# Optimization experiments

Measured on AMD Instinct MI355X. Metric: run time of the kernel, lower is better.

Reference implementation:

```python
"""Two-layer hybrid decoder trunk with parallel head groups (Hymba-style).

Each layer (sandwich RMSNorm around every sub-layer):
  x += 0.5 * post1(SwiGLU_1(pre1(x)))                      # macaron half-step FFN
  x +=       post2(W_out . concat[gn(A), gn(B), gn(C)])     # parallel token mixers on pre2(x)
  x += 0.5 * post3(SwiGLU_2(pre3(x)))                      # macaron half-step FFN
A = Griffin RG-LRU group, B = sliding-window GQA with attention sinks (NoPE),
C = Conformer convolution group. One combined input projection W_in feeds all
groups; one output projection W_out merges them.
Input x: (BATCH, SEQ, D_MODEL) float32. Output: (BATCH, SEQ, D_MODEL).
"""
import math
import jax, jax.numpy as jnp
from jax import lax

D_MODEL = 1024
BATCH = 8
SEQ = 4096
DEPTH = 2

D_FF = 2816
HEAD_DIM = 64
W_A = 256
A_BLOCKS = 4
A_BLOCK_W = W_A // A_BLOCKS
LRU_C = 8.0
LRU_CONV = 4
N_Q_HEADS = 8
N_KV_HEADS = 2
W_B = N_Q_HEADS * HEAD_DIM
WINDOW = 128
BLK = 128
W_C = 256
C_CONV = 31
D_MIX = W_A + W_B + W_C
OFF_LRU_X = 0
OFF_LRU_GATE = OFF_LRU_X + W_A
OFF_Q = OFF_LRU_GATE + W_A
OFF_K = OFF_Q + W_B
OFF_V = OFF_K + N_KV_HEADS * HEAD_DIM
OFF_GLU = OFF_V + N_KV_HEADS * HEAD_DIM
D_IN_PROJ = OFF_GLU + 2 * W_C
NORM_EPS = 1e-6
LN_EPS = 1e-5
NEG_BIG = -1e30


def rms_norm(x, g):
    xf = x.astype(jnp.float32)
    y = xf * lax.rsqrt(jnp.mean(xf * xf, axis=-1, keepdims=True) + NORM_EPS)
    return (y * g.astype(jnp.float32)).astype(x.dtype)


def layer_norm(x, g, b):
    xf = x.astype(jnp.float32)
    mu = jnp.mean(xf, axis=-1, keepdims=True)
    xc = xf - mu
    var = jnp.mean(xc * xc, axis=-1, keepdims=True)
    y = xc * lax.rsqrt(var + LN_EPS) * g.astype(jnp.float32) + b.astype(jnp.float32)
    return y.astype(x.dtype)


def swiglu(x, w_gu, w_down):
    g, u = jnp.split(x @ w_gu, 2, axis=-1)
    return (jax.nn.silu(g) * u) @ w_down


def causal_depthwise_conv(x, w, b):
    k = w.shape[0]
    y = lax.conv_general_dilated(
        x, w[:, None, :], window_strides=(1,), padding=[(k - 1, 0)],
        dimension_numbers=("NWC", "WIO", "NWC"), feature_group_count=x.shape[-1])
    return y + b


def rg_lru(x, w_a, b_a, w_x, b_x, lam):
    bsz, s, w = x.shape
    xb = x.reshape(bsz, s, A_BLOCKS, A_BLOCK_W)
    r = jax.nn.sigmoid(jnp.einsum("bshi,hij->bshj", xb, w_a).reshape(bsz, s, w) + b_a)
    i = jax.nn.sigmoid(jnp.einsum("bshi,hij->bshj", xb, w_x).reshape(bsz, s, w) + b_x)
    log_a = -LRU_C * r.astype(jnp.float32) * jax.nn.softplus(-lam.astype(jnp.float32))
    a = jnp.exp(log_a)
    u = jnp.sqrt(-jnp.expm1(2.0 * log_a)) * (i * x).astype(jnp.float32)

    def combine(left, right):
        a1, b1 = left
        a2, b2 = right
        return a1 * a2, a2 * b1 + b2

    _, h = lax.associative_scan(combine, (a, u), axis=1)
    return h.astype(x.dtype)


def sliding_window_attention_sinks(q, k, v, sinks):
    bsz, s, h, d = q.shape
    kvh = k.shape[2]
    grp = h // kvh
    nblk = s // BLK
    qb = q.reshape(bsz, nblk, BLK, kvh, grp, d)

    def banded(t):
        cur = t.reshape(bsz, nblk, BLK, kvh, d)
        prev = jnp.pad(t, ((0, 0), (BLK, 0), (0, 0), (0, 0)))[:, :s].reshape(bsz, nblk, BLK, kvh, d)
        return jnp.concatenate([prev, cur], axis=2)

    kw, vw = banded(k), banded(v)
    scores = jnp.einsum("bnqkgd,bnjkd->bnkgqj", qb, kw).astype(jnp.float32) * (1.0 / math.sqrt(d))
    qi = jnp.arange(BLK)[:, None]
    kj = jnp.arange(2 * BLK)[None, :]
    rel = BLK + qi - kj
    k_pos = (jnp.arange(nblk)[:, None, None] - 1) * BLK + kj[None]
    mask = (rel >= 0)[None] & (rel < WINDOW)[None] & (k_pos >= 0)
    scores = jnp.where(mask[None, :, None, None], scores, NEG_BIG)
    sink = sinks.astype(jnp.float32).reshape(1, 1, kvh, grp, 1, 1)
    m = jnp.maximum(jnp.max(scores, axis=-1, keepdims=True), sink)
    p = jnp.exp(scores - m)
    p = p / (jnp.sum(p, axis=-1, keepdims=True) + jnp.exp(sink - m))
    o = jnp.einsum("bnkgqj,bnjkd->bnqkgd", p.astype(v.dtype), vw)
    return o.reshape(bsz, s, h * d)


def conformer_conv(glu_in, w, b, ln_g, ln_b):
    a, g = jnp.split(glu_in, 2, axis=-1)
    y = a * jax.nn.sigmoid(g)
    y = causal_depthwise_conv(y, w, b)
    y = layer_norm(y, ln_g, ln_b)
    return jax.nn.silu(y)


def setup_inputs(seed: int = 0) -> dict:
    key = jax.random.key(seed)
    ks = iter(jax.random.split(key, 40))
    L = DEPTH

    def nrm(shape, scale):
        return scale * jax.random.normal(next(ks), shape, jnp.float32)

    def gain(shape):
        return 1.0 + 0.05 * jax.random.normal(next(ks), shape, jnp.float32)

    a0 = jax.random.uniform(next(ks), (L, W_A), jnp.float32, minval=0.9, maxval=0.999)
    return {
        "x": jax.random.normal(next(ks), (BATCH, SEQ, D_MODEL), jnp.float32),
        "ffn1_pre_g": gain((L, D_MODEL)),
        "ffn1_w_gu": nrm((L, D_MODEL, 2 * D_FF), D_MODEL ** -0.5),
        "ffn1_w_down": nrm((L, D_FF, D_MODEL), D_FF ** -0.5),
        "ffn1_post_g": gain((L, D_MODEL)),
        "mix_pre_g": gain((L, D_MODEL)),
        "w_in": nrm((L, D_MODEL, D_IN_PROJ), D_MODEL ** -0.5),
        "lru_conv_w": nrm((L, LRU_CONV, W_A), LRU_CONV ** -0.5),
        "lru_conv_b": nrm((L, W_A), 0.02),
        "lru_w_a": nrm((L, A_BLOCKS, A_BLOCK_W, A_BLOCK_W), A_BLOCK_W ** -0.5),
        "lru_b_a": nrm((L, W_A), 0.02),
        "lru_w_x": nrm((L, A_BLOCKS, A_BLOCK_W, A_BLOCK_W), A_BLOCK_W ** -0.5),
        "lru_b_x": nrm((L, W_A), 0.02),
        "lru_lambda": jnp.log(a0) - jnp.log1p(-a0),
        "attn_sinks": nrm((L, N_Q_HEADS), 0.5),
        "conv_w": nrm((L, C_CONV, W_C), C_CONV ** -0.5),
        "conv_b": nrm((L, W_C), 0.02),
        "conv_ln_g": gain((L, W_C)),
        "conv_ln_b": nrm((L, W_C), 0.02),
        "group_g": gain((L, D_MIX)),
        "w_out": nrm((L, D_MIX, D_MODEL), D_MIX ** -0.5),
        "mix_post_g": gain((L, D_MODEL)),
        "ffn2_pre_g": gain((L, D_MODEL)),
        "ffn2_w_gu": nrm((L, D_MODEL, 2 * D_FF), D_MODEL ** -0.5),
        "ffn2_w_down": nrm((L, D_FF, D_MODEL), D_FF ** -0.5),
        "ffn2_post_g": gain((L, D_MODEL)),
    }


def reference(x, ffn1_pre_g, ffn1_w_gu, ffn1_w_down, ffn1_post_g, mix_pre_g, w_in,
              lru_conv_w, lru_conv_b, lru_w_a, lru_b_a, lru_w_x, lru_b_x, lru_lambda,
              attn_sinks, conv_w, conv_b, conv_ln_g, conv_ln_b, group_g, w_out,
              mix_post_g, ffn2_pre_g, ffn2_w_gu, ffn2_w_down, ffn2_post_g):
    bsz, s, _ = x.shape
    for l in range(DEPTH):
        x = x + 0.5 * rms_norm(swiglu(rms_norm(x, ffn1_pre_g[l]), ffn1_w_gu[l], ffn1_w_down[l]), ffn1_post_g[l])

        hn = rms_norm(x, mix_pre_g[l])
        proj = hn @ w_in[l]
        lru_x = proj[..., OFF_LRU_X:OFF_LRU_GATE]
        lru_gate = proj[..., OFF_LRU_GATE:OFF_Q]
        q = proj[..., OFF_Q:OFF_K].reshape(bsz, s, N_Q_HEADS, HEAD_DIM)
        k = proj[..., OFF_K:OFF_V].reshape(bsz, s, N_KV_HEADS, HEAD_DIM)
        v = proj[..., OFF_V:OFF_GLU].reshape(bsz, s, N_KV_HEADS, HEAD_DIM)
        glu_in = proj[..., OFF_GLU:]

        y_a = jax.nn.gelu(lru_gate) * rg_lru(
            causal_depthwise_conv(lru_x, lru_conv_w[l], lru_conv_b[l]),
            lru_w_a[l], lru_b_a[l], lru_w_x[l], lru_b_x[l], lru_lambda[l])
        y_b = sliding_window_attention_sinks(q, k, v, attn_sinks[l])
        y_c = conformer_conv(glu_in, conv_w[l], conv_b[l], conv_ln_g[l], conv_ln_b[l])

        gg = group_g[l]
        y = jnp.concatenate([
            rms_norm(y_a, gg[:W_A]),
            rms_norm(y_b, gg[W_A:W_A + W_B]),
            rms_norm(y_c, gg[W_A + W_B:]),
        ], axis=-1)
        x = x + rms_norm(y @ w_out[l], mix_post_g[l])

        x = x + 0.5 * rms_norm(swiglu(rms_norm(x, ffn2_pre_g[l]), ffn2_w_gu[l], ffn2_w_down[l]), ffn2_post_g[l])
    return x
```

## Files before the change

### kernel.hip

```cpp
#include <hip/hip_runtime.h>
#include <hip/hip_cooperative_groups.h>
#include <cstdio>
#include <cstdint>
namespace cg = cooperative_groups;

namespace pg8 {
#define PG8_LAS __attribute__((address_space(3)))
typedef unsigned short bf16_t;
typedef short bf16x8 __attribute__((ext_vector_type(8)));
typedef float f32x4 __attribute__((ext_vector_type(4)));
typedef unsigned u32x4 __attribute__((ext_vector_type(4)));
constexpr int BM = 256, BK = 64, HALF = 128, HTB = HALF * BK * 2, STAGE_BYTES = 8 * HTB, NXCD = 8, WGM = 8;

__host__ __device__ __forceinline__ int lds_byte(int r, int c) { const int st = (r >> 4) * 2 + (c >> 5), rr = r & 15, cc = c & 31, ob = rr * 64 + cc * 2; return st * 1024 + (ob ^ (((ob >> 9) & 1) << 5)); }
__host__ __device__ __forceinline__ void stage_rc(int b, int& R, int& C) { const int st = b / 1024, sb = b % 1024, swz = sb ^ (((sb >> 9) & 1) << 5); R = (st >> 1) * 16 + swz / 64; C = (st & 1) * 32 + (swz % 64) / 2; }
__host__ __device__ __forceinline__ int perm32(int rho) { const int n = rho >> 4, i = rho & 15; return 8 * (i >> 2) + 4 * n + (i & 3); }

struct Unit { int pm, pn; };
struct Gemm { const bf16_t* A; const bf16_t* Bt; int M, N, K; };

struct StaticOrder {
    int nM, nN, nwg, G, c;
    __host__ __device__ void init(int M, int N, int G_, int c_) { nM = M / BM; nN = N / BM; nwg = nM * nN; G = G_; c = c_; }
    __host__ __device__ bool next(int i, Unit& u) const {
        const long L = (long)i * G + c; if (L >= nwg) return false;
        int wgid = (int)L; { const int q = nwg / NXCD, r = nwg % NXCD, xcd = wgid % NXCD, off = wgid / NXCD; wgid = (xcd < r ? xcd * (q + 1) : r * (q + 1) + (xcd - r) * q) + off; }
        const int nig = WGM * nN, gid = wgid / nig, fm = gid * WGM, gsz = (nM - fm) < WGM ? (nM - fm) : WGM;
        u.pm = fm + ((wgid % nig) % gsz); u.pn = (wgid % nig) / gsz; return true;
    }
    __device__ __forceinline__ void a_ready(const Unit&) const {}
    __device__ __forceinline__ void done(const Unit&) const {}
};

__device__ __forceinline__ unsigned cvt_pk_bf16(float lo, float hi) { unsigned r; asm volatile("v_cvt_pk_bf16_f32 %0, %1, %2" : "=v"(r) : "v"(lo), "v"(hi)); return r; }

template <bool SCALE> struct EpiBf16T {
    static constexpr bool PERM = true, AFTER_DRAIN = false;
    bf16_t* O; int ldc; const float* rs;
    __device__ __forceinline__ void operator()(const f32x4 (&acc)[2][2][4][2], const Unit& u, int wr, int wc, int fr, int fq) const {
        const int row0 = u.pm * BM + wr * 64 + fr; const int col0 = u.pn * BM + wc * 32 + 8 * fq;
#pragma unroll
        for (int ai = 0; ai < 2; ++ai)
#pragma unroll
            for (int m = 0; m < 4; ++m) { const int row = row0 + ai * HALF + m * 16; bf16_t* rowp = O + (size_t)row * ldc + col0;
                float sc = 1.f; if (SCALE) { const f32x4 p4 = *(const f32x4*)(rs + (size_t)row * 4); sc = rsqrtf(((p4[0] + p4[1]) + (p4[2] + p4[3])) * (1.f / 1024.f) + 1e-6f); }
#pragma unroll
                for (int bj = 0; bj < 2; ++bj) { const f32x4 v0 = acc[ai][bj][m][0] * sc, v1 = acc[ai][bj][m][1] * sc;
                    u32x4 w; w.x = cvt_pk_bf16(v0[0], v0[1]); w.y = cvt_pk_bf16(v0[2], v0[3]); w.z = cvt_pk_bf16(v1[0], v1[1]); w.w = cvt_pk_bf16(v1[2], v1[3]);
                    *(u32x4*)(rowp + bj * HALF) = w; } }
    }
};
typedef EpiBf16T<false> EpiBf16; typedef EpiBf16T<true> EpiBf16S;
typedef float f32x2 __attribute__((ext_vector_type(2)));
__device__ __forceinline__ float silu_mul(float g, float u) { return g * u * __builtin_amdgcn_rcpf(1.f + __expf(-g)); }
struct EpiSwiGLU {
    static constexpr bool PERM = true, AFTER_DRAIN = false;
    bf16_t* O; int ldc; const float* rs;
    __device__ __forceinline__ void operator()(const f32x4 (&acc)[2][2][4][2], const Unit& u, int wr, int wc, int fr, int fq) const {
        const int row0 = u.pm * BM + wr * 64 + fr; const int col0 = u.pn * HALF + wc * 32 + 8 * fq;
#pragma unroll
        for (int ai = 0; ai < 2; ++ai)
#pragma unroll
            for (int m = 0; m < 4; ++m) { const int row = row0 + ai * HALF + m * 16; bf16_t* rowp = O + (size_t)row * ldc + col0;
                const f32x4 p4 = *(const f32x4*)(rs + (size_t)row * 4); const float sc = rsqrtf(((p4[0] + p4[1]) + (p4[2] + p4[3])) * (1.f / 1024.f) + 1e-6f);
                const float kk = -1.4426950408889634f * sc, sc2 = sc * sc;
                u32x4 w; unsigned wq[4];
#pragma unroll
                for (int q = 0; q < 4; ++q) { const int n = q >> 1, e0 = (q & 1) * 2;
                    const f32x2 gg = (f32x2){acc[ai][0][m][n][e0], acc[ai][0][m][n][e0 + 1]}, uu = (f32x2){acc[ai][1][m][n][e0], acc[ai][1][m][n][e0 + 1]};
                    const f32x2 t = gg * kk; f32x2 d; d.x = __builtin_amdgcn_exp2f(t.x); d.y = __builtin_amdgcn_exp2f(t.y); d = d + 1.0f;
                    f32x2 r; r.x = __builtin_amdgcn_rcpf(d.x); r.y = __builtin_amdgcn_rcpf(d.y);
                    const f32x2 o = ((gg * uu) * sc2) * r;
                    wq[q] = cvt_pk_bf16(o.x, o.y); }
                w.x = wq[0]; w.y = wq[1]; w.z = wq[2]; w.w = wq[3];
                *(u32x4*)rowp = w; }
    }
};


template <class Epi, class Sched, bool ALIGN_EPI = false, bool SP2 = false>
__device__ __forceinline__ void gemm_phase(PG8_LAS unsigned char* lds, const Gemm g, const Sched& S, const Epi& E) {
    int tid_ = threadIdx.x; asm volatile("" : "+v"(tid_));
    const int tid = tid_, wid = __builtin_amdgcn_readfirstlane(tid >> 6), lane = tid & 63, wr = wid >> 2, wc = wid & 3, fr = lane & 15, fq = lane >> 4;
    const int K = g.K, nt = K / BK;
    unsigned voffA[2], voffB[2];
#pragma unroll
    for (int i = 0; i < 2; ++i) { int R, C; stage_rc(tid * 16 + i * 8192, R, C); const int Rb = Epi::PERM ? ((R & ~31) + perm32(R & 31)) : R;
        voffA[i] = (unsigned)(R * K + C) * 2u; voffB[i] = (unsigned)(Rb * K + C) * 2u; }
    const size_t kstep = (size_t)(BK * 2);
    const size_t hstep = (size_t)HALF * K * 2;
    const size_t tstep = 2 * hstep;
    const unsigned ldsw = (unsigned)wid * 1024u;
    const int aoff = lds_byte(wr * 64 + fr, fq * 8), boff = lds_byte(wc * 32 + fr, fq * 8);
#define PG8_SA(b, h) (((b) * 2 + (h)) * HTB)
#define PG8_SB(b, h) ((4 + (b) * 2 + (h)) * HTB)
#define PG8_STAGE(bufoff, gbase, voff) do { _Pragma("unroll") for (int _i = 0; _i < 2; ++_i) \
        __builtin_amdgcn_global_load_lds((const unsigned*)((const char*)(gbase) + (voff)[_i]), (PG8_LAS unsigned*)(lds + (bufoff) + ldsw + _i * 8192), 16, 0, 0); } while (0)
// ... 102 lines not shown
typedef unsigned short bf16_t;
typedef float f32x4 __attribute__((ext_vector_type(4)));
typedef unsigned u32x4 __attribute__((ext_vector_type(4)));
typedef unsigned u32x2 __attribute__((ext_vector_type(2)));
typedef short bf16x8 __attribute__((ext_vector_type(8)));
#define LAS __attribute__((address_space(3)))

constexpr int NWAVES = 8;
constexpr int SEQ = 4096, NB = 8, TOK = NB * SEQ, DM = 1024, FF = 2816, NP = 1792;
constexpr int OFF_GATE = 256, OFF_Q = 512, OFF_K = 1024, OFF_V = 1152, OFF_GLU = 1280;
constexpr float NORM_EPS = 1e-6f, LN_EPS = 1e-5f;

constexpr size_t MiB = 1u << 20;
constexpr size_t W_GU = (size_t)2 * FF * DM * 2, W_DOWN = (size_t)DM * FF * 2, W_IN = (size_t)NP * DM * 2, W_OUT = (size_t)DM * DM * 2;
constexpr size_t WO_GU1 = 0, WO_DOWN1 = WO_GU1 + W_GU, WO_IN = WO_DOWN1 + W_DOWN, WO_OUT = WO_IN + W_IN, WO_GU2 = WO_OUT + W_OUT, WO_DOWN2 = WO_GU2 + W_GU, W_LAYER = WO_DOWN2 + W_DOWN;
constexpr size_t WS_W = 1 * MiB;
constexpr size_t WS_H = 80 * MiB;
constexpr size_t WS_Y = 144 * MiB;
constexpr size_t WS_ACT = 208 * MiB;
constexpr size_t WS_PROJ = 208 * MiB;
constexpr size_t WS_YMIX = 320 * MiB;
constexpr size_t WS_PH = 384 * MiB;
constexpr size_t WS_AGG = 416 * MiB;
constexpr size_t WS_RS = 417 * MiB;
constexpr size_t WS_SLOTS = 418 * MiB;
constexpr size_t SLOT_BANK = (size_t)TOK * 4 * 8;
constexpr size_t WS_END = 424 * MiB;
static_assert(WS_W + 2 * W_LAYER <= WS_H, "weights fit");

constexpr size_t CTL_CNT = 65536;
constexpr size_t CTL_CNT_BYTES = 6 * 32768;
constexpr size_t CTL_SLOTS = 524288;
constexpr int XL_OFF = 131072 + 1024;
constexpr int LDS_BYTES = 147456;

__device__ __forceinline__ float bflo(unsigned u) { return __uint_as_float(u << 16); }
__device__ __forceinline__ float bfhi(unsigned u) { return __uint_as_float(u & 0xffff0000u); }
__device__ __forceinline__ float bf1(bf16_t u) { return __uint_as_float((unsigned)u << 16); }
__device__ __forceinline__ unsigned pk2(float lo, float hi) { return pg8::cvt_pk_bf16(lo, hi); }
#define DPP_ADD(v, ctrl) ((v) + __builtin_bit_cast(float, __builtin_amdgcn_update_dpp(0, __builtin_bit_cast(int, (v)), (ctrl), 0xF, 0xF, false)))
__device__ __forceinline__ float wave_sum(float v) {
    v = DPP_ADD(v, 0xB1);
    v = DPP_ADD(v, 0x4E);
    v = DPP_ADD(v, 0x141);
    v = DPP_ADD(v, 0x140);
    return (__builtin_bit_cast(float, __builtin_amdgcn_readlane(__builtin_bit_cast(int, v), 0)) + __builtin_bit_cast(float, __builtin_amdgcn_readlane(__builtin_bit_cast(int, v), 16))) +
           (__builtin_bit_cast(float, __builtin_amdgcn_readlane(__builtin_bit_cast(int, v), 32)) + __builtin_bit_cast(float, __builtin_amdgcn_readlane(__builtin_bit_cast(int, v), 48)));
}
__device__ __forceinline__ float sigmoidf_(float x) { return __builtin_amdgcn_rcpf(1.f + __expf(-x)); }
__device__ __forceinline__ float dot4(f32x4 a) { return (a.x * a.x + a.y * a.y) + (a.z * a.z + a.w * a.w); }
__device__ __forceinline__ float gelu_tanh(float x) {
    const float z = 0.7978845608028654f * (x + 0.044715f * x * x * x);
    const float t = 1.f - 2.f * __builtin_amdgcn_rcpf(__expf(2.f * z) + 1.f);
    return 0.5f * x * (1.f + t);
}

__device__ __forceinline__ void transpose_item(const float* W, int K, int N, bf16_t* WT, bool gu, const float* gain, int item, int lane) {
    const int nblk = N / 64, kb = item / nblk, nb = item % nblk, k0 = 64 * kb, n = 64 * nb + lane;
    float v[64];
    const float* wp = W + (size_t)k0 * N + n;
#pragma unroll
    for (int i = 0; i < 64; ++i) v[i] = __builtin_nontemporal_load(wp + (size_t)i * N);
    if (gain) {
#pragma unroll
        for (int i = 0; i < 64; ++i) v[i] *= gain[k0 + i]; }
    int row = n;
// ... 206 lines not shown
        for (int j = 0; j < 9; ++j)
#pragma unroll
            for (int e = 0; e < 4; ++e) { const float p = __expf(s[j][e] - m); s[j][e] = p; sum += p; }
        sum += __shfl_xor(sum, 16); sum += __shfl_xor(sum, 32);
        const float inv = 1.f / (sum + __expf(sink - m));
        bf16x8 pf[5];
#pragma unroll
        for (int kk = 0; kk < 4; ++kk) {
            u32x4 w; w.x = pk2(s[2 * kk][0], s[2 * kk][1]); w.y = pk2(s[2 * kk][2], s[2 * kk][3]); w.z = pk2(s[2 * kk + 1][0], s[2 * kk + 1][1]); w.w = pk2(s[2 * kk + 1][2], s[2 * kk + 1][3]);
            pf[kk] = __builtin_bit_cast(bf16x8, w);
        }
        { u32x4 w; w.x = pk2(s[8][0], s[8][1]); w.y = pk2(s[8][2], s[8][3]); w.z = 0u; w.w = 0u; pf[4] = __builtin_bit_cast(bf16x8, w); }
        bf16_t* op = ymix + qtok * DM + 256 + hq * 64 + 4 * g;
#pragma unroll
        for (int dt = 0; dt < 4; ++dt) {
            f32x4 o = (f32x4){0.f, 0.f, 0.f, 0.f};
#pragma unroll
            for (int kk = 0; kk < 5; ++kk) {
                const bf16_t* vp = Vt + (dt * 16 + q16) * 264 + kt0 + kk * 32 + 4 * g;
                const u32x2 lo = *(const u32x2*)vp, hi = (kk < 4) ? *(const u32x2*)(vp + 16) : lo;
                const u32x4 vw = (u32x4){lo.x, lo.y, hi.x, hi.y};
                o = __builtin_amdgcn_mfma_f32_16x16x32_bf16(__builtin_bit_cast(bf16x8, vw), pf[kk], o, 0, 0, 0);
            }
            u32x2 w; w.x = pk2(o[0] * inv, o[1] * inv); w.y = pk2(o[2] * inv, o[3] * inv);
            *(u32x2*)(op + dt * 16) = w;
        }
    }
    __syncthreads();
}

__device__ __forceinline__ void conf_phase(int bx, int G, unsigned char* smem, int tid, int lane, int wave, const bf16_t* proj,
                                           const float* cw, const float* cbias, const float* lng, const float* lnb, const float* gg, bf16_t* ymix) {
    constexpr int NITEM = NB * 128;
    f32x4 w[31];
#pragma unroll
    for (int k = 0; k < 31; ++k) w[k] = *(const f32x4*)(cw + k * 256 + 4 * lane);
    const f32x4 bias = ((const f32x4*)cbias)[lane];
    const f32x4 lg = ((const f32x4*)lng)[lane], lb = ((const f32x4*)lnb)[lane], ggv = ((const f32x4*)gg)[lane];
    u32x4 rav[4], rgv[4];
#define CONF_FETCH(item) do { const int b_ = (item) >> 7, t0_ = ((item) & 127) * 32; _Pragma("unroll") for (int i = 0; i < 4; ++i) { const int p = tid + 512 * i; const int row = p >> 5, c8 = p & 31; const int t = t0_ - 30 + row; \
        rav[i] = (u32x4){0u, 0u, 0u, 0u}; rgv[i] = (u32x4){0u, 0u, 0u, 0u}; \
        if (p < 62 * 32 && t >= 0) { const bf16_t* src = proj + ((size_t)b_ * SEQ + t) * NP + OFF_GLU + c8 * 8; rav[i] = *(const u32x4*)src; rgv[i] = *(const u32x4*)(src + 256); } } } while (0)
    if (bx < NITEM) CONF_FETCH(bx);
    int buf = 0;
    for (int item = bx; item < NITEM; item += G, buf ^= 1) {
        const int b = item >> 7, t0 = (item & 127) * 32;
        float* st = (float*)(smem + buf * 63488);
#pragma unroll
        for (int i = 0; i < 4; ++i) {
            const int p = tid + 512 * i; const int row = p >> 5, c8 = p & 31;
            if (p < 62 * 32) {
                const u32x4 av = rav[i], gv = rgv[i];
                f32x4 y0, y1;
                y0.x = bflo(av.x) * sigmoidf_(bflo(gv.x)); y0.y = bfhi(av.x) * sigmoidf_(bfhi(gv.x));
                y0.z = bflo(av.y) * sigmoidf_(bflo(gv.y)); y0.w = bfhi(av.y) * sigmoidf_(bfhi(gv.y));
                y1.x = bflo(av.z) * sigmoidf_(bflo(gv.z)); y1.y = bfhi(av.z) * sigmoidf_(bfhi(gv.z));
                y1.z = bflo(av.w) * sigmoidf_(bflo(gv.w)); y1.w = bfhi(av.w) * sigmoidf_(bfhi(gv.w));
                *(f32x4*)(st + row * 256 + c8 * 8) = y0; *(f32x4*)(st + row * 256 + c8 * 8 + 4) = y1;
            }
        }
        __syncthreads();
        if (item + G < NITEM) CONF_FETCH(item + G);
        f32x4 acc[4];
#pragma unroll
        for (int j = 0; j < 4; ++j) acc[j] = bias;
        const float* sw = st + (wave * 4) * 256 + 4 * lane;
#pragma unroll
        for (int r = 0; r < 34; ++r) {
            const f32x4 v = *(const f32x4*)(sw + r * 256);
#pragma unroll
            for (int j = 0; j < 4; ++j) { const int k = r - j; if (k >= 0 && k <= 30) acc[j] += w[k] * v; }
        }
#pragma unroll
        for (int j = 0; j < 4; ++j) {
            const int tau = wave * 4 + j;
            const f32x4 v = acc[j];
            const float mu = wave_sum((v.x + v.y) + (v.z + v.w)) * (1.f / 256.f);
            const f32x4 d = v - mu;
            const float rstd = rsqrtf(wave_sum(dot4(d)) * (1.f / 256.f) + LN_EPS);
            f32x4 y = d * rstd * lg + lb;
            y.x *= sigmoidf_(y.x); y.y *= sigmoidf_(y.y); y.z *= sigmoidf_(y.z); y.w *= sigmoidf_(y.w);
            const float r = rsqrtf(wave_sum(dot4(y)) * (1.f / 256.f) + NORM_EPS);
            const f32x4 o = y * r * ggv;
            u32x2 wv; wv.x = pk2(o.x, o.y); wv.y = pk2(o.z, o.w);
            *(u32x2*)(ymix + ((size_t)b * SEQ + t0 + tau) * DM + 768 + 4 * lane) = wv;
        }
    }
#undef CONF_FETCH
    __syncthreads();
}

__device__ __forceinline__ void mix2_item(int item, unsigned char* smem, int tid, int lane, int wave, const bf16_t* proj, const unsigned* PH, const float* AGG, const float* gg, bf16_t* ymix) {
    const int b = item >> 6, c = item & 63;
    float* segA = (float*)smem;
    float* segH = (float*)(smem + 8192);
    {
        const int seg = (c + 7) >> 3; const int c0 = wave * seg; const int c1 = (c0 + seg < c) ? c0 + seg : c;
        const float* ag = AGG + ((size_t)(b * 64) * 256 + 4 * lane) * 2;
        f32x4 lo[8], hi[8];
#pragma unroll
        for (int k = 0; k < 8; ++k) { const int cc = c0 + k;
            if (cc < c1) { lo[k] = *(const f32x4*)(ag + (size_t)cc * 512); hi[k] = *(const f32x4*)(ag + (size_t)cc * 512 + 4); }
            else { lo[k] = (f32x4){1.f, 0.f, 1.f, 0.f}; hi[k] = (f32x4){1.f, 0.f, 1.f, 0.f}; } }
        f32x4 A = (f32x4){1.f, 1.f, 1.f, 1.f}, Hh = (f32x4){0.f, 0.f, 0.f, 0.f};
#pragma unroll
        for (int k = 0; k < 8; ++k) {
            Hh.x = lo[k].x * Hh.x + lo[k].y; A.x *= lo[k].x; Hh.y = lo[k].z * Hh.y + lo[k].w; A.y *= lo[k].z;
            Hh.z = hi[k].x * Hh.z + hi[k].y; A.z *= hi[k].x; Hh.w = hi[k].z * Hh.w + hi[k].w; A.w *= hi[k].z; }
        *(f32x4*)(segA + wave * 256 + 4 * lane) = A; *(f32x4*)(segH + wave * 256 + 4 * lane) = Hh;
// ... 85 lines not shown
    }
    __syncthreads();
}
constexpr int MISC_OFF = 147456 - 16;

struct Args { const float* in[26]; float* out; unsigned char* ws; };

__device__ __forceinline__ const Args* args_ptr() {
    const Args* ap = (const Args*)__builtin_amdgcn_kernarg_segment_ptr();
    asm volatile("" : "+s"(ap));
    return ap;
}
#define WSP(off) (ap->ws + (off))
#define AIN(k) (ap->in[k])

#ifndef REP_GEMM
#define REP_GEMM 1
#endif
#ifndef REP_SYNC
#define REP_SYNC 1
#endif
#ifndef REP_MIX
#define REP_MIX 1
#endif
#ifndef REP_NORM
#define REP_NORM 1
#endif
#ifndef REP_P0
#define REP_P0 1
#endif
#define GSYNC() do { _Pragma("nounroll") for (int r_ = 0; r_ < REP_SYNC; ++r_) { const Args* ap_ = args_ptr(); XcdBarrier b_; b_.bar = (unsigned*)ap_->ws; b_.x = xb_xcc_id(); b_.st = (volatile LAS unsigned*)(ldsl + MISC_OFF); xcd_barrier(b_); } } while (0)
#define TID_VARS int tid_ = threadIdx.x; asm volatile("" : "+v"(tid_)); const int tid = tid_, lane = tid & 63, wave = __builtin_amdgcn_readfirstlane(tid >> 6); int G_ = gridDim.x, bx_ = blockIdx.x; asm volatile("" : "+s"(G_), "+s"(bx_)); const int G = G_, bx = bx_; const int gw = bx * NWAVES + wave, NGW = G * NWAVES; (void)lane; (void)gw; (void)NGW; (void)tid
#define GEMM_PHASE(EPI, AOFF, WOFF, NN, KK, OOFF, LDC, RSP) do { _Pragma("nounroll") for (int r_ = 0; r_ < REP_GEMM; ++r_) { const Args* ap = args_ptr(); \
        pg8::Gemm g{(const bf16_t*)WSP(AOFF), (const bf16_t*)WSP(WS_W + (size_t)l * W_LAYER + (WOFF)), TOK, NN, KK}; pg8::StaticOrder S; S.init(TOK, NN, (int)gridDim.x, (int)blockIdx.x); \
        pg8::EPI E{(bf16_t*)WSP(OOFF), LDC, RSP}; pg8::gemm_phase<pg8::EPI, pg8::StaticOrder, true, true>(ldsl, g, S, E); } } while (0)
namespace pg8 {
template <bool FINAL, int GIN, int GOFF, int SCALE2, int BANK> struct EpiNormRes {
    static constexpr bool PERM = true, AFTER_DRAIN = false;
    __device__ __forceinline__ void operator()(const f32x4 (&acc)[2][2][4][2], const Unit& u, int wr_, int wc_, int fr_, int fq_) const {
        int wr = wr_, wc = wc_, fr = fr_, fq = fq_; asm volatile("" : "+s"(wr), "+s"(wc), "+v"(fr), "+v"(fq));
        const Args* ap = args_ptr();
        bf16_t* XB = (bf16_t*)(ap->ws + WS_H); float* out = ap->out; const float* g = ap->in[GIN] + GOFF; const float scale = 0.5f * SCALE2;
        unsigned long long* slots = (unsigned long long*)(ap->ws + WS_SLOTS + (size_t)BANK * SLOT_BANK); float* ssp = (float*)(ap->ws + WS_RS);
        PG8_LAS unsigned char* xl = (PG8_LAS unsigned char*)(XL_OFF);
        PG8_LAS float* P = (PG8_LAS float*)xl;
        PG8_LAS float* Sx = (PG8_LAS float*)(xl + 4096);
        const int lane = fr + 16 * fq, wid = wr * 4 + wc;
#pragma unroll
        for (int ai = 0; ai < 2; ++ai)
#pragma unroll
            for (int m = 0; m < 4; ++m) {
                float sq = 0.f;
#pragma unroll
                for (int bj = 0; bj < 2; ++bj)
#pragma unroll
                    for (int n = 0; n < 2; ++n) { const f32x4 x = acc[ai][bj][m][n]; sq += (x[0] * x[0] + x[1] * x[1]) + (x[2] * x[2] + x[3] * x[3]); }
                sq += __shfl_xor(sq, 16); sq += __shfl_xor(sq, 32);
                if (fq == 0) P[(ai * HALF + wr * 64 + m * 16 + fr) * 4 + wc] = sq;
            }
        asm volatile("s_waitcnt lgkmcnt(0)" ::: "memory"); __builtin_amdgcn_s_barrier(); asm volatile("" ::: "memory");
        const int col0 = u.pn * BM + wc * 32 + 8 * fq;
        u32x4 xpre[4][2];
#pragma unroll
        for (int m = 0; m < 4; ++m)
#pragma unroll
            for (int bj = 0; bj < 2; ++bj) xpre[m][bj] = *(const u32x4*)(XB + (size_t)(u.pm * BM + wr * 64 + m * 16 + fr) * 1024 + col0 + bj * HALF);
        if (lane < 32) {
            const int row = wid * 32 + lane;
// ... 40 lines not shown
            if (lane < 32) { const int row = wid * 32 + lane; const f32x4 p = *(const PG8_LAS f32x4*)(P + row * 4); ssp[(size_t)(u.pm * BM + row) * 4 + u.pn] = (p[0] + p[1]) + (p[2] + p[3]); }
        }
    }
};

}

#define GEMM_FUSED(FINAL, AOFF, WOFF, KK, GIN, GOFF, SCALE2, BANK) do { const Args* ap = args_ptr(); \
        pg8::Gemm g{(const bf16_t*)WSP(AOFF), (const bf16_t*)WSP(WS_W + (size_t)l * W_LAYER + (WOFF)), TOK, DM, KK}; pg8::StaticOrder S; S.init(TOK, DM, (int)gridDim.x, (int)blockIdx.x); \
        typedef pg8::EpiNormRes<FINAL, GIN, GOFF, SCALE2, BANK> EpiT; EpiT E; \
        pg8::gemm_phase<EpiT, pg8::StaticOrder, true, true>(ldsl, g, S, E); } while (0)
template <int l> __device__ __forceinline__ void layer_body(unsigned char* lds, LAS unsigned char* ldsl, cg::grid_group& grid) {
        GEMM_PHASE(EpiSwiGLU, WS_H, WO_GU1, 2 * FF, DM, WS_ACT, FF, (const float*)WSP(WS_RS));
        GSYNC();
        GEMM_FUSED(false, WS_ACT, WO_DOWN1, FF, 4, l * DM, 1, 3 * l + 0);
        GSYNC();
        GEMM_PHASE(EpiBf16S, WS_H, WO_IN, NP, DM, WS_PROJ, NP, (const float*)WSP(WS_RS));
        GSYNC();
        _Pragma("nounroll") for (int rm_ = 0; rm_ < REP_MIX; ++rm_) {
#ifndef SKIP_LRU
            { TID_VARS; const Args* ap = args_ptr();
              for (int it = gw; it < NB * 64 * 4; it += NGW)
                lru_local_item(it, lane, lds + wave * 17408, (const bf16_t*)WSP(WS_PROJ), AIN(7) + l * 4 * 256, AIN(8) + l * 256, AIN(9) + l * 16384, AIN(10) + l * 256,
                               AIN(11) + l * 16384, AIN(12) + l * 256, AIN(13) + l * 256, (unsigned*)WSP(WS_PH), (float*)WSP(WS_AGG)); }
#endif
            __syncthreads();
#ifndef SKIP_ATTN
            { TID_VARS; const Args* ap = args_ptr();
              for (int it = bx; it < NB * 2 * 32; it += G) attn_item(it, lds, tid, lane, wave, (const bf16_t*)WSP(WS_PROJ), AIN(14) + l * 8, (bf16_t*)WSP(WS_YMIX)); }
#endif
#ifndef SKIP_CONF
            { TID_VARS; const Args* ap = args_ptr();
              conf_phase(bx, G, lds, tid, lane, wave, (const bf16_t*)WSP(WS_PROJ), AIN(15) + l * 31 * 256, AIN(16) + l * 256, AIN(17) + l * 256, AIN(18) + l * 256, AIN(19) + l * 1024 + 768, (bf16_t*)WSP(WS_YMIX)); }
            if (l == 0) asm volatile("s_nop 0\n\ts_nop 0\n\ts_nop 0\n\ts_nop 0\n\ts_nop 0\n\ts_nop 0\n\ts_nop 0\n\ts_nop 0\n\ts_nop 0\n\ts_nop 0\n\ts_nop 0" ::: ); else asm volatile("s_nop 0\n\ts_nop 0\n\ts_nop 0\n\ts_nop 0\n\ts_nop 0\n\ts_nop 0\n\ts_nop 0\n\ts_nop 0\n\ts_nop 0\n\ts_nop 0\n\ts_nop 0\n\ts_nop 0" ::: );
#endif
        }
        GSYNC();
#ifndef SKIP_MIX2
        { TID_VARS; const Args* ap = args_ptr();
          for (int it = bx; it < NB * 64; it += G) mix2_item(it, lds, tid, lane, wave, (const bf16_t*)WSP(WS_PROJ), (const unsigned*)WSP(WS_PH), (const float*)WSP(WS_AGG), AIN(19) + l * 1024, (bf16_t*)WSP(WS_YMIX)); }
#endif
        GSYNC();
        GEMM_FUSED(false, WS_YMIX, WO_OUT, DM, 21, l * DM, 2, 3 * l + 1);
        GSYNC();
        GEMM_PHASE(EpiSwiGLU, WS_H, WO_GU2, 2 * FF, DM, WS_ACT, FF, (const float*)WSP(WS_RS));
        GSYNC();
        if (l == 0) { GEMM_FUSED(false, WS_ACT, WO_DOWN2, FF, 25, 0, 1, 3 * l + 2); GSYNC(); }
        else GEMM_FUSED(true, WS_ACT, WO_DOWN2, FF, 25, DM, 1, 3 * l + 2);
}

__global__ void __launch_bounds__(NWAVES * 64, 2) hymba_fwd(Args args_unused) {
    extern __shared__ __attribute__((aligned(16))) unsigned char lds[];
    cg::grid_group grid = cg::this_grid();
    LAS unsigned char* ldsl = (LAS unsigned char*)lds;
    if (threadIdx.x < 2) ((volatile LAS unsigned*)(ldsl + MISC_OFF))[threadIdx.x] = 0u;
    if (blockIdx.x == 0) { const Args* ap = args_ptr(); for (int i = threadIdx.x; i < XCD_BAR_WORDS; i += NWAVES * 64) ((unsigned*)ap->ws)[i] = 0u; }
    { const Args* ap = args_ptr(); u32x4* cz = (u32x4*)(ap->ws + WS_SLOTS); for (int i = blockIdx.x * (NWAVES * 64) + threadIdx.x; i < (int)(6 * SLOT_BANK / 16); i += gridDim.x * NWAVES * 64) cz[i] = (u32x4){0u, 0u, 0u, 0u}; }
    __syncthreads();

    _Pragma("nounroll") for (int rp_ = 0; rp_ < REP_P0; ++rp_) {
        TID_VARS; const Args* ap = args_ptr();
        constexpr int I_GU = (DM / 64) * (2 * FF / 64), I_DOWN = (FF / 64) * (DM / 64), I_IN = (DM / 64) * (NP / 64), I_OUT = (DM / 64) * (DM / 64);
        constexpr int I_LAYER = 2 * I_GU + 2 * I_DOWN + I_IN + I_OUT;
        for (int it = gw; it < 2 * I_LAYER; it += NGW) {
            const int l = it / I_LAYER; int r = it % I_LAYER;
            unsigned char* wb = WSP(WS_W + (size_t)l * W_LAYER);
            if (r < I_GU) { transpose_item(AIN(2) + (size_t)l * DM * 2 * FF, DM, 2 * FF, (bf16_t*)(wb + WO_GU1), true, AIN(1) + l * DM, r, lane); continue; } r -= I_GU;
            if (r < I_GU) { transpose_item(AIN(23) + (size_t)l * DM * 2 * FF, DM, 2 * FF, (bf16_t*)(wb + WO_GU2), true, AIN(22) + l * DM, r, lane); continue; } r -= I_GU;
            if (r < I_DOWN) { transpose_item(AIN(3) + (size_t)l * FF * DM, FF, DM, (bf16_t*)(wb + WO_DOWN1), false, nullptr, r, lane); continue; } r -= I_DOWN;
            if (r < I_DOWN) { transpose_item(AIN(24) + (size_t)l * FF * DM, FF, DM, (bf16_t*)(wb + WO_DOWN2), false, nullptr, r, lane); continue; } r -= I_DOWN;
            if (r < I_IN) { transpose_item(AIN(6) + (size_t)l * DM * NP, DM, NP, (bf16_t*)(wb + WO_IN), false, AIN(5) + l * DM, r, lane); continue; } r -= I_IN;
            transpose_item(AIN(20) + (size_t)l * DM * DM, DM, DM, (bf16_t*)(wb + WO_OUT), false, nullptr, r, lane);
        }
        norm_phase<0>(gw, NGW, lane, AIN(0), nullptr, (bf16_t*)WSP(WS_H), nullptr, nullptr, 1.f, (float*)WSP(WS_RS));
    }
    grid.sync();
    if (threadIdx.x == 0) { const Args* ap = args_ptr(); (void)xb_add(&((unsigned*)ap->ws)[XB_XCNT(xb_xcc_id())], 1u); }

    layer_body<0>(lds, ldsl, grid);
    layer_body<1>(lds, ldsl, grid);
}

extern "C" void kernel_launch(void* const* d_in, const int* in_sizes, int n_in, void* d_out, int out_size, void* d_ws, size_t ws_size, hipStream_t stream) {
    static int grid = 0;
    if (grid == 0) {
        if (n_in != 26 || out_size != TOK * DM || ws_size < WS_END) { fprintf(stderr, "kernel_launch: unexpected shapes (n_in %d out %d ws %zu)\n", n_in, out_size, ws_size); grid = -1; return; }
// ... 18 lines not shown
```

Baseline: 2.836 ms.

## Prefetch RMS row-scale stats into LDS and restructure conformer depthwise conv

GEMM phases that use a row-wise RMS scale now prefetch each tile's per-row partial sums into a double-buffered LDS table through global_load_lds when the A tile becomes ready. The epilogue reads from LDS instead of issuing scattered global loads. The conformer depthwise conv is also reorganised to one channel per thread, with 31 scalar weights held in registers and a register sliding window over 38 inputs. Its output goes through an LDS staging buffer and an extra barrier before the LayerNorm pass. This replaces the previous per-wave f32x4 scheme and its double-buffered input staging, and stray s_nop padding is moved around.

```diff
diff --git a/kernel.hip b/kernel.hip
--- a/kernel.hip
+++ b/kernel.hip
@@ -16,7 +16,7 @@
 __host__ __device__ __forceinline__ void stage_rc(int b, int& R, int& C) { const int st = b / 1024, sb = b % 1024, swz = sb ^ (((sb >> 9) & 1) << 5); R = (st >> 1) * 16 + swz / 64; C = (st & 1) * 32 + (swz % 64) / 2; }
 __host__ __device__ __forceinline__ int perm32(int rho) { const int n = rho >> 4, i = rho & 15; return 8 * (i >> 2) + 4 * n + (i & 3); }
 
-struct Unit { int pm, pn; };
+struct Unit { int pm, pn, par; };
 struct Gemm { const bf16_t* A; const bf16_t* Bt; int M, N, K; };
 
 struct StaticOrder {
@@ -26,24 +26,32 @@
         const long L = (long)i * G + c; if (L >= nwg) return false;
         int wgid = (int)L; { const int q = nwg / NXCD, r = nwg % NXCD, xcd = wgid % NXCD, off = wgid / NXCD; wgid = (xcd < r ? xcd * (q + 1) : r * (q + 1) + (xcd - r) * q) + off; }
         const int nig = WGM * nN, gid = wgid / nig, fm = gid * WGM, gsz = (nM - fm) < WGM ? (nM - fm) : WGM;
-        u.pm = fm + ((wgid % nig) % gsz); u.pn = (wgid % nig) / gsz; return true;
+        u.pm = fm + ((wgid % nig) % gsz); u.pn = (wgid % nig) / gsz; u.par = i & 1; return true;
     }
     __device__ __forceinline__ void a_ready(const Unit&) const {}
     __device__ __forceinline__ void done(const Unit&) const {}
 };
 
+struct StaticOrderRS : StaticOrder {
+    const float* ssp; PG8_LAS unsigned char* tab;
+    __device__ __forceinline__ void a_ready(const Unit& u) const {
+        const int tid = threadIdx.x; const int wid = __builtin_amdgcn_readfirstlane(tid >> 6), lane = tid & 63;
+        if (wid < 4) __builtin_amdgcn_global_load_lds((const unsigned*)(ssp + ((size_t)u.pm * BM + wid * 64 + lane) * 4), (PG8_LAS unsigned*)(tab + u.par * 4096 + wid * 1024), 16, 0, 0);
+    }
+};
+
 __device__ __forceinline__ unsigned cvt_pk_bf16(float lo, float hi) { unsigned r; asm volatile("v_cvt_pk_bf16_f32 %0, %1, %2" : "=v"(r) : "v"(lo), "v"(hi)); return r; }
 
 template <bool SCALE> struct EpiBf16T {
     static constexpr bool PERM = true, AFTER_DRAIN = false;
-    bf16_t* O; int ldc; const float* rs;
+    bf16_t* O; int ldc; PG8_LAS unsigned char* rs;
     __device__ __forceinline__ void operator()(const f32x4 (&acc)[2][2][4][2], const Unit& u, int wr, int wc, int fr, int fq) const {
         const int row0 = u.pm * BM + wr * 64 + fr; const int col0 = u.pn * BM + wc * 32 + 8 * fq;
 #pragma unroll
         for (int ai = 0; ai < 2; ++ai)
 #pragma unroll
             for (int m = 0; m < 4; ++m) { const int row = row0 + ai * HALF + m * 16; bf16_t* rowp = O + (size_t)row * ldc + col0;
-                float sc = 1.f; if (SCALE) { const f32x4 p4 = *(const f32x4*)(rs + (size_t)row * 4); sc = rsqrtf(((p4[0] + p4[1]) + (p4[2] + p4[3])) * (1.f / 1024.f) + 1e-6f); }
+                float sc = 1.f; if (SCALE) { const f32x4 p4 = *(const PG8_LAS f32x4*)(rs + u.par * 4096 + (wr * 64 + fr + ai * HALF + m * 16) * 16); sc = rsqrtf(((p4[0] + p4[1]) + (p4[2] + p4[3])) * (1.f / 1024.f) + 1e-6f); }
 #pragma unroll
                 for (int bj = 0; bj < 2; ++bj) { const f32x4 v0 = acc[ai][bj][m][0] * sc, v1 = acc[ai][bj][m][1] * sc;
                     u32x4 w; w.x = cvt_pk_bf16(v0[0], v0[1]); w.y = cvt_pk_bf16(v0[2], v0[3]); w.z = cvt_pk_bf16(v1[0], v1[1]); w.w = cvt_pk_bf16(v1[2], v1[3]);
@@ -55,14 +63,14 @@
 __device__ __forceinline__ float silu_mul(float g, float u) { return g * u * __builtin_amdgcn_rcpf(1.f + __expf(-g)); }
 struct EpiSwiGLU {
     static constexpr bool PERM = true, AFTER_DRAIN = false;
-    bf16_t* O; int ldc; const float* rs;
+    bf16_t* O; int ldc; PG8_LAS unsigned char* rs;
     __device__ __forceinline__ void operator()(const f32x4 (&acc)[2][2][4][2], const Unit& u, int wr, int wc, int fr, int fq) const {
         const int row0 = u.pm * BM + wr * 64 + fr; const int col0 = u.pn * HALF + wc * 32 + 8 * fq;
 #pragma unroll
         for (int ai = 0; ai < 2; ++ai)
 #pragma unroll
             for (int m = 0; m < 4; ++m) { const int row = row0 + ai * HALF + m * 16; bf16_t* rowp = O + (size_t)row * ldc + col0;
-                const f32x4 p4 = *(const f32x4*)(rs + (size_t)row * 4); const float sc = rsqrtf(((p4[0] + p4[1]) + (p4[2] + p4[3])) * (1.f / 1024.f) + 1e-6f);
+                const f32x4 p4 = *(const PG8_LAS f32x4*)(rs + u.par * 4096 + (wr * 64 + fr + ai * HALF + m * 16) * 16); const float sc = rsqrtf(((p4[0] + p4[1]) + (p4[2] + p4[3])) * (1.f / 1024.f) + 1e-6f);
                 const float kk = -1.4426950408889634f * sc, sc2 = sc * sc;
                 u32x4 w; unsigned wq[4];
 #pragma unroll
@@ -231,6 +239,7 @@
 constexpr size_t CTL_CNT_BYTES = 6 * 32768;
 constexpr size_t CTL_SLOTS = 524288;
 constexpr int XL_OFF = 131072 + 1024;
+constexpr int RSTAB_OFF = 131072 + 7168;
 constexpr int LDS_BYTES = 147456;
 
 __device__ __forceinline__ float bflo(unsigned u) { return __uint_as_float(u << 16); }
@@ -503,20 +512,21 @@
 __device__ __forceinline__ void conf_phase(int bx, int G, unsigned char* smem, int tid, int lane, int wave, const bf16_t* proj,
                                            const float* cw, const float* cbias, const float* lng, const float* lnb, const float* gg, bf16_t* ymix) {
     constexpr int NITEM = NB * 128;
-    f32x4 w[31];
-#pragma unroll
-    for (int k = 0; k < 31; ++k) w[k] = *(const f32x4*)(cw + k * 256 + 4 * lane);
-    const f32x4 bias = ((const f32x4*)cbias)[lane];
+    float* st = (float*)smem;
+    float* ot = (float*)(smem + 63488);
+    const int ch = tid & 255, th = tid >> 8;
+    float w[31];
+#pragma unroll
+    for (int k = 0; k < 31; ++k) w[k] = cw[k * 256 + ch];
+    const float bias = cbias[ch];
     const f32x4 lg = ((const f32x4*)lng)[lane], lb = ((const f32x4*)lnb)[lane], ggv = ((const f32x4*)gg)[lane];
     u32x4 rav[4], rgv[4];
 #define CONF_FETCH(item) do { const int b_ = (item) >> 7, t0_ = ((item) & 127) * 32; _Pragma("unroll") for (int i = 0; i < 4; ++i) { const int p = tid + 512 * i; const int row = p >> 5, c8 = p & 31; const int t = t0_ - 30 + row; \
         rav[i] = (u32x4){0u, 0u, 0u, 0u}; rgv[i] = (u32x4){0u, 0u, 0u, 0u}; \
         if (p < 62 * 32 && t >= 0) { const bf16_t* src = proj + ((size_t)b_ * SEQ + t) * NP + OFF_GLU + c8 * 8; rav[i] = *(const u32x4*)src; rgv[i] = *(const u32x4*)(src + 256); } } } while (0)
     if (bx < NITEM) CONF_FETCH(bx);
-    int buf = 0;
-    for (int item = bx; item < NITEM; item += G, buf ^= 1) {
+    for (int item = bx; item < NITEM; item += G) {
         const int b = item >> 7, t0 = (item & 127) * 32;
-        float* st = (float*)(smem + buf * 63488);
 #pragma unroll
         for (int i = 0; i < 4; ++i) {
             const int p = tid + 512 * i; const int row = p >> 5, c8 = p & 31;
@@ -532,20 +542,23 @@
         }
         __syncthreads();
         if (item + G < NITEM) CONF_FETCH(item + G);
-        f32x4 acc[4];
-#pragma unroll
-        for (int j = 0; j < 4; ++j) acc[j] = bias;
-        const float* sw = st + (wave * 4) * 256 + 4 * lane;
-#pragma unroll
-        for (int r = 0; r < 34; ++r) {
-            const f32x4 v = *(const f32x4*)(sw + r * 256);
-#pragma unroll
-            for (int j = 0; j < 4; ++j) { const int k = r - j; if (k >= 0 && k <= 30) acc[j] += w[k] * v; }
-        }
-#pragma unroll
-        for (int j = 0; j < 4; ++j) {
-            const int tau = wave * 4 + j;
-            const f32x4 v = acc[j];
+#pragma unroll 1
+        for (int gi = 0; gi < 2; ++gi) {
+            const int tau0 = th * 16 + gi * 8;
+            float in[38];
+#pragma unroll
+            for (int i = 0; i < 38; ++i) in[i] = st[(tau0 + i) * 256 + ch];
+#pragma unroll
+            for (int o = 0; o < 8; ++o) { float acc = bias;
+#pragma unroll
+                for (int k = 0; k < 31; ++k) acc += w[k] * in[o + k];
+                ot[(tau0 + o) * 256 + ch] = acc; }
+        }
+        __syncthreads();
+#pragma unroll 2
+        for (int i = 0; i < 4; ++i) {
+            const int tau = wave * 4 + i;
+            const f32x4 v = *(const f32x4*)(ot + tau * 256 + 4 * lane);
             const float mu = wave_sum((v.x + v.y) + (v.z + v.w)) * (1.f / 256.f);
             const f32x4 d = v - mu;
             const float rstd = rsqrtf(wave_sum(dot4(d)) * (1.f / 256.f) + LN_EPS);
@@ -697,8 +710,8 @@
 #define GSYNC() do { _Pragma("nounroll") for (int r_ = 0; r_ < REP_SYNC; ++r_) { const Args* ap_ = args_ptr(); XcdBarrier b_; b_.bar = (unsigned*)ap_->ws; b_.x = xb_xcc_id(); b_.st = (volatile LAS unsigned*)(ldsl + MISC_OFF); xcd_barrier(b_); } } while (0)
 #define TID_VARS int tid_ = threadIdx.x; asm volatile("" : "+v"(tid_)); const int tid = tid_, lane = tid & 63, wave = __builtin_amdgcn_readfirstlane(tid >> 6); int G_ = gridDim.x, bx_ = blockIdx.x; asm volatile("" : "+s"(G_), "+s"(bx_)); const int G = G_, bx = bx_; const int gw = bx * NWAVES + wave, NGW = G * NWAVES; (void)lane; (void)gw; (void)NGW; (void)tid
 #define GEMM_PHASE(EPI, AOFF, WOFF, NN, KK, OOFF, LDC, RSP) do { _Pragma("nounroll") for (int r_ = 0; r_ < REP_GEMM; ++r_) { const Args* ap = args_ptr(); \
-        pg8::Gemm g{(const bf16_t*)WSP(AOFF), (const bf16_t*)WSP(WS_W + (size_t)l * W_LAYER + (WOFF)), TOK, NN, KK}; pg8::StaticOrder S; S.init(TOK, NN, (int)gridDim.x, (int)blockIdx.x); \
-        pg8::EPI E{(bf16_t*)WSP(OOFF), LDC, RSP}; pg8::gemm_phase<pg8::EPI, pg8::StaticOrder, true, true>(ldsl, g, S, E); } } while (0)
+        pg8::Gemm g{(const bf16_t*)WSP(AOFF), (const bf16_t*)WSP(WS_W + (size_t)l * W_LAYER + (WOFF)), TOK, NN, KK}; pg8::StaticOrderRS S; S.init(TOK, NN, (int)gridDim.x, (int)blockIdx.x); S.ssp = RSP; S.tab = ldsl + RSTAB_OFF; \
+        pg8::EPI E{(bf16_t*)WSP(OOFF), LDC, ldsl + RSTAB_OFF}; pg8::gemm_phase<pg8::EPI, pg8::StaticOrderRS, true, true>(ldsl, g, S, E); } } while (0)
 namespace pg8 {
 template <bool FINAL, int GIN, int GOFF, int SCALE2, int BANK> struct EpiNormRes {
     static constexpr bool PERM = true, AFTER_DRAIN = false;
@@ -805,7 +818,6 @@
 #ifndef SKIP_CONF
             { TID_VARS; const Args* ap = args_ptr();
               conf_phase(bx, G, lds, tid, lane, wave, (const bf16_t*)WSP(WS_PROJ), AIN(15) + l * 31 * 256, AIN(16) + l * 256, AIN(17) + l * 256, AIN(18) + l * 256, AIN(19) + l * 1024 + 768, (bf16_t*)WSP(WS_YMIX)); }
-            if (l == 0) asm volatile("s_nop 0\n\ts_nop 0\n\ts_nop 0\n\ts_nop 0\n\ts_nop 0\n\ts_nop 0\n\ts_nop 0\n\ts_nop 0\n\ts_nop 0\n\ts_nop 0\n\ts_nop 0" ::: ); else asm volatile("s_nop 0\n\ts_nop 0\n\ts_nop 0\n\ts_nop 0\n\ts_nop 0\n\ts_nop 0\n\ts_nop 0\n\ts_nop 0\n\ts_nop 0\n\ts_nop 0\n\ts_nop 0\n\ts_nop 0" ::: );
 #endif
         }
         GSYNC();
@@ -825,6 +837,7 @@
 __global__ void __launch_bounds__(NWAVES * 64, 2) hymba_fwd(Args args_unused) {
     extern __shared__ __attribute__((aligned(16))) unsigned char lds[];
     cg::grid_group grid = cg::this_grid();
+    asm volatile("s_nop 0\n\ts_nop 0" ::: );
     LAS unsigned char* ldsl = (LAS unsigned char*)lds;
     if (threadIdx.x < 2) ((volatile LAS unsigned*)(ldsl + MISC_OFF))[threadIdx.x] = 0u;
     if (blockIdx.x == 0) { const Args* ap = args_ptr(); for (int i = threadIdx.x; i < XCD_BAR_WORDS; i += NWAVES * 64) ((unsigned*)ap->ws)[i] = 0u; }
```

After: 2.761 ms. 2.7% less time.
